# Kernel tuning notes

Hardware: AMD Instinct MI355X
Metric: run time of the kernel (lower is better)

The kernel has to match this reference:

```python
import jax, jax.numpy as jnp
from jax import lax

D_MODEL = 1024
BATCH = 4
SEQ = 4096
DEPTH = 2
DEC_BATCH = 128
DEC_SEQ = 1
PAST_LEN = 8192

N_MIXERS = 2
HEAD_DIM = 64
RWKV_HEADS = D_MODEL // HEAD_DIM
DECAY_LORA = 64
AAA_LORA = 64
GATE_LORA = 128
N_MIX_VEC = 6
ATT_HEADS = D_MODEL // HEAD_DIM
KV_HEADS = 4
GROUP = ATT_HEADS // KV_HEADS
WINDOW = 128
ATT_BLOCK = 128
ROPE_DIM = HEAD_DIM // 4
ROPE_THETA = 500000.0
D_FF = 4 * D_MODEL
N_RWKV = (DEPTH + N_MIXERS - 1) // N_MIXERS
N_ATTN = DEPTH // N_MIXERS
NORM_EPS = 1e-6
LNX_EPS = 64e-5
N_ADA = 6


def rms_norm(x, g):
    xf = x.astype(jnp.float32)
    y = xf * lax.rsqrt(jnp.mean(xf * xf, axis=-1, keepdims=True) + NORM_EPS)
    return (y * g.astype(jnp.float32)).astype(x.dtype)


def ada_params(c, w, b):
    m = jax.nn.silu(c) @ w + b
    m = m.reshape(c.shape[0], N_ADA, 1, D_MODEL)
    return [m[:, i] for i in range(N_ADA)]


def pre_norm(x, g, shift, scale):
    return rms_norm(x, g) * (1 + scale) + shift


def rope_partial(x, pos):
    half = ROPE_DIM // 2
    inv_freq = ROPE_THETA ** (-jnp.arange(half, dtype=jnp.float32) / half)
    ang = pos.astype(jnp.float32)[:, None] * inv_freq[None, :]
    cos = jnp.cos(ang)[:, None, :]
    sin = jnp.sin(ang)[:, None, :]
    xf = x[..., :ROPE_DIM].astype(jnp.float32)
    x1, x2 = xf[..., :half], xf[..., half:]
    rot = jnp.concatenate([x1 * cos - x2 * sin, x2 * cos + x1 * sin], axis=-1).astype(x.dtype)
    return jnp.concatenate([rot, x[..., ROPE_DIM:]], axis=-1)


def sink_softmax(scores, sink):
    s = sink[:, :, None, None]
    m = jnp.maximum(jnp.max(scores, axis=-1, keepdims=True), s)
    p = jnp.exp(scores - m)
    return p / (jnp.sum(p, axis=-1, keepdims=True) + jnp.exp(s - m))


def sq_relu_mlp(h, w_up, w_down):
    return jnp.square(jax.nn.relu(h @ w_up)) @ w_down


def wkv7_step(state, inp):
    r_t, w_t, k_t, v_t, a_t, b_t = inp
    sa = jnp.einsum('bhij,bhj->bhi', state, a_t)
    state = (state * w_t[:, :, None, :] + sa[..., None] * b_t[:, :, None, :]
             + v_t[..., None] * k_t[:, :, None, :])
    y = jnp.einsum('bhij,bhj->bhi', state, r_t)
    return state, y


def rwkv7_time_mix(h, shift_prev, wkv_prev, mix, w_r, w_k, w_v, w_o, w0, w1, w2,
                   a0, a1, a2, g1, g2, k_k, k_a, r_k, lnx_g, lnx_b):
    B, S, D = h.shape
    H, N = RWKV_HEADS, HEAD_DIM
    f32 = jnp.float32
    prev = jnp.concatenate([shift_prev[:, None, :].astype(h.dtype), h[:, :-1]], axis=1)
    xx = prev - h
    xr, xw, xk, xv, xa, xg = [h + xx * mix[i] for i in range(N_MIX_VEC)]
    r = xr @ w_r
    k = xk @ w_k
    v = xv @ w_v
    w = -jax.nn.softplus(-(w0 + jnp.tanh(xw @ w1) @ w2)) - 0.5
    a = jax.nn.sigmoid(a0 + (xa @ a1) @ a2)
    g = jax.nn.sigmoid(xg @ g1) @ g2
    heads = lambda t: t.reshape(B, S, H, N).astype(f32)
    kk = heads(k * k_k)
    kk = kk / jnp.maximum(jnp.sqrt(jnp.sum(kk * kk, axis=-1, keepdims=True)), 1e-12)
    k = k * (1 + (a - 1) * k_a)
    r_h, k_h, v_h, a_h = heads(r), heads(k), heads(v), heads(a)
    decay = jnp.exp(-jnp.exp(heads(w)))
    seq_first = lambda t: jnp.moveaxis(t, 1, 0)
    xs = tuple(seq_first(t) for t in (r_h, decay, k_h, v_h, -kk, kk * a_h))
    state, y = lax.scan(wkv7_step, wkv_prev.astype(f32), xs)
    y = jnp.moveaxis(y, 0, 1)
    mu = jnp.mean(y, axis=-1, keepdims=True)
    var = jnp.mean(jnp.square(y - mu), axis=-1, keepdims=True)
    y = ((y - mu) * lax.rsqrt(var + LNX_EPS) * lnx_g.astype(f32).reshape(H, N)
         + lnx_b.astype(f32).reshape(H, N))
    bonus = jnp.sum(r_h * k_h * r_k.astype(f32), axis=-1, keepdims=True) * v_h
    out = ((y + bonus).reshape(B, S, D).astype(h.dtype) * g) @ w_o
    return out, h[:, -1], state.astype(wkv_prev.dtype)


def qkv_proj(h, w_qkv, b_qkv, pos):
    B, S, _ = h.shape
    qkv = h @ w_qkv + b_qkv
    nq, nk = ATT_HEADS * HEAD_DIM, KV_HEADS * HEAD_DIM
    q = qkv[..., :nq].reshape(B, S, ATT_HEADS, HEAD_DIM)
    k = qkv[..., nq:nq + nk].reshape(B, S, KV_HEADS, HEAD_DIM)
    v = qkv[..., nq + nk:].reshape(B, S, KV_HEADS, HEAD_DIM)
    return rope_partial(q, pos), rope_partial(k, pos), v


def swa_prompt(h, w_qkv, b_qkv, w_o, sink):
    B, S, _ = h.shape
    pos = jnp.arange(S, dtype=jnp.int32)
    q, k, v = qkv_proj(h, w_qkv, b_qkv, pos)
    nb = S // ATT_BLOCK
    qb = q.reshape(B, nb, ATT_BLOCK, KV_HEADS, GROUP, HEAD_DIM)
    kb = k.reshape(B, nb, ATT_BLOCK, KV_HEADS, HEAD_DIM)
    vb = v.reshape(B, nb, ATT_BLOCK, KV_HEADS, HEAD_DIM)

    def with_prev(t):
        prev = jnp.concatenate([jnp.zeros_like(t[:, :1]), t[:, :-1]], axis=1)
        return jnp.concatenate([prev, t], axis=2)

    kw, vw = with_prev(kb), with_prev(vb)
    scores = jnp.einsum('bnqkgd,bnskd->bnkgqs', qb, kw,
                        preferred_element_type=jnp.float32) * (HEAD_DIM ** -0.5)
    blk = jnp.arange(nb, dtype=jnp.int32)[:, None, None]
    qpos = blk * ATT_BLOCK + jnp.arange(ATT_BLOCK, dtype=jnp.int32)[None, :, None]
    kpos = (blk - 1) * ATT_BLOCK + jnp.arange(2 * ATT_BLOCK, dtype=jnp.int32)[None, None, :]
    mask = (kpos <= qpos) & (kpos >= qpos - WINDOW) & (kpos >= 0)
    scores = jnp.where(mask[None, :, None, None], scores, -jnp.inf)
    probs = sink_softmax(scores, sink.astype(jnp.float32).reshape(KV_HEADS, GROUP)).astype(h.dtype)
    o = jnp.einsum('bnkgqs,bnskd->bnqkgd', probs, vw).reshape(B, S, ATT_HEADS * HEAD_DIM)
    w_keep = min(WINDOW, S)
    return o @ w_o, k[:, S - w_keep:], v[:, S - w_keep:]


def swa_sample(h, k_buf, v_buf, w_qkv, b_qkv, w_o, sink):
    B, S, _ = h.shape
    W = k_buf.shape[1]
    qpos = PAST_LEN + jnp.arange(S, dtype=jnp.int32)
    q, k, v = qkv_proj(h, w_qkv, b_qkv, qpos)
    k_all = jnp.concatenate([k_buf.astype(k.dtype), k], axis=1)
    v_all = jnp.concatenate([v_buf.astype(v.dtype), v], axis=1)
    kpos = jnp.concatenate([PAST_LEN - W + jnp.arange(W, dtype=jnp.int32), qpos])
    mask = (kpos[None, :] <= qpos[:, None]) & (kpos[None, :] >= qpos[:, None] - WINDOW)
    qg = q.reshape(B, S, KV_HEADS, GROUP, HEAD_DIM)
    scores = jnp.einsum('bqkgd,bskd->bkgqs', qg, k_all,
                        preferred_element_type=jnp.float32) * (HEAD_DIM ** -0.5)
    scores = jnp.where(mask, scores, -jnp.inf)
    probs = sink_softmax(scores, sink.astype(jnp.float32).reshape(KV_HEADS, GROUP)).astype(h.dtype)
    o = jnp.einsum('bkgqs,bskd->bqkgd', probs, v_all).reshape(B, S, ATT_HEADS * HEAD_DIM)
    return o @ w_o, k_all[:, S:], v_all[:, S:]


def setup_inputs(seed: int = 0) -> dict:
    key = jax.random.key(seed)
    ks = iter(jax.random.split(key, 64))
    f32 = jnp.float32

    def nrm(shape, scale):
        return jax.random.normal(next(ks), shape, f32) * scale

    def uni(shape, lo, hi):
        return jax.random.uniform(next(ks), shape, f32, lo, hi)

    D, H, N = D_MODEL, RWKV_HEADS, HEAD_DIM
    w_buf = min(WINDOW, PAST_LEN)
    qkv_out = (ATT_HEADS + 2 * KV_HEADS) * HEAD_DIM
    return {
        'x_prompt': nrm((BATCH, SEQ, D), 1.0),
        'x_sample': nrm((DEC_BATCH, DEC_SEQ, D), 1.0),
        'c_prompt': nrm((BATCH, D), 1.0),
        'c_sample': nrm((DEC_BATCH, D), 1.0),
        'state_wkv': nrm((N_RWKV, DEC_BATCH, H, N, N), 0.3),
        'state_shift': nrm((N_RWKV, DEC_BATCH, D), 1.0),
        'cache_k': nrm((N_ATTN, DEC_BATCH, w_buf, KV_HEADS, HEAD_DIM), 1.0),
        'cache_v': nrm((N_ATTN, DEC_BATCH, w_buf, KV_HEADS, HEAD_DIM), 1.0),
        'norm1_g': 1.0 + nrm((DEPTH, D), 0.05),
        'norm2_g': 1.0 + nrm((DEPTH, D), 0.05),
        'ada_w': nrm((DEPTH, D, N_ADA * D), 0.5 * D ** -0.5),
        'ada_b': nrm((DEPTH, N_ADA * D), 0.02),
        'mlp_up': nrm((DEPTH, D, D_FF), D ** -0.5),
        'mlp_down': nrm((DEPTH, D_FF, D), D_FF ** -0.5),
        'final_g': 1.0 + nrm((D,), 0.05),
        'rw_mix': uni((N_RWKV, N_MIX_VEC, D), 0.0, 1.0),
        'rw_wr': nrm((N_RWKV, D, D), D ** -0.5),
        'rw_wk': nrm((N_RWKV, D, D), D ** -0.5),
        'rw_wv': nrm((N_RWKV, D, D), D ** -0.5),
        'rw_wo': nrm((N_RWKV, D, D), D ** -0.5),
        'rw_w0': uni((N_RWKV, D), -6.0, 1.0),
        'rw_w1': nrm((N_RWKV, D, DECAY_LORA), D ** -0.5),
        'rw_w2': nrm((N_RWKV, DECAY_LORA, D), 0.5 * DECAY_LORA ** -0.5),
        'rw_a0': nrm((N_RWKV, D), 0.5),
        'rw_a1': nrm((N_RWKV, D, AAA_LORA), D ** -0.5),
        'rw_a2': nrm((N_RWKV, AAA_LORA, D), 0.5 * AAA_LORA ** -0.5),
        'rw_g1': nrm((N_RWKV, D, GATE_LORA), D ** -0.5),
        'rw_g2': nrm((N_RWKV, GATE_LORA, D), GATE_LORA ** -0.5),
        'rw_kk': 0.85 + nrm((N_RWKV, D), 0.05),
        'rw_ka': 1.0 + nrm((N_RWKV, D), 0.05),
        'rw_rk': nrm((N_RWKV, H, N), 0.1),
        'rw_lnx_g': 1.0 + nrm((N_RWKV, D), 0.05),
        'rw_lnx_b': nrm((N_RWKV, D), 0.02),
        'at_wqkv': nrm((N_ATTN, D, qkv_out), D ** -0.5),
        'at_bqkv': nrm((N_ATTN, qkv_out), 0.02),
        'at_wo': nrm((N_ATTN, ATT_HEADS * HEAD_DIM, D), (ATT_HEADS * HEAD_DIM) ** -0.5),
        'at_sink': nrm((N_ATTN, ATT_HEADS), 1.0),
    }


def reference(x_prompt, x_sample, c_prompt, c_sample, state_wkv, state_shift, cache_k, cache_v,
              norm1_g, norm2_g, ada_w, ada_b, mlp_up, mlp_down, final_g,
              rw_mix, rw_wr, rw_wk, rw_wv, rw_wo, rw_w0, rw_w1, rw_w2, rw_a0, rw_a1, rw_a2,
              rw_g1, rw_g2, rw_kk, rw_ka, rw_rk, rw_lnx_g, rw_lnx_b,
              at_wqkv, at_bqkv, at_wo, at_sink):
    xp, xs = x_prompt, x_sample
    bp = xp.shape[0]
    wkv_p, wkv_s, sh_p, sh_s = [], [], [], []
    k_p, k_s, v_p, v_s = [], [], [], []
    for i in range(DEPTH):
        mp = ada_params(c_prompt, ada_w[i], ada_b[i])
        ms = ada_params(c_sample, ada_w[i], ada_b[i])
        hp = pre_norm(xp, norm1_g[i], mp[0], mp[1])
        hs = pre_norm(xs, norm1_g[i], ms[0], ms[1])
        j = i // N_MIXERS
        if i % N_MIXERS == 0:
            prm = (rw_mix[j], rw_wr[j], rw_wk[j], rw_wv[j], rw_wo[j], rw_w0[j], rw_w1[j], rw_w2[j],
                   rw_a0[j], rw_a1[j], rw_a2[j], rw_g1[j], rw_g2[j], rw_kk[j], rw_ka[j], rw_rk[j],
                   rw_lnx_g[j], rw_lnx_b[j])
            zero_shift = jnp.zeros((bp, D_MODEL), hp.dtype)
            zero_wkv = jnp.zeros((bp, RWKV_HEADS, HEAD_DIM, HEAD_DIM), hp.dtype)
            op, shift_new_p, wkv_new_p = rwkv7_time_mix(hp, zero_shift, zero_wkv, *prm)
            os_, shift_new_s, wkv_new_s = rwkv7_time_mix(hs, state_shift[j], state_wkv[j], *prm)
            sh_p.append(shift_new_p)
# ... rest of the reference not shown
```

## Files before the change

kernel.hip:

```cpp
#include <hip/hip_runtime.h>
#include <hip/hip_cooperative_groups.h>
#include <cstdio>
namespace cg = cooperative_groups;

typedef unsigned short u16;
typedef __attribute__((ext_vector_type(8))) short bf16x8;
typedef __attribute__((ext_vector_type(4))) float f32x4;

constexpr int NP = 16384, MROWS = 16512, MPAD = 16640;
constexpr int NTHR = 512;
constexpr size_t MEG = 1048576;
constexpr int LDH = 1088, LDU = 4160;

constexpr size_t O_Y = 0, O_WKVP = 16908288, O_WKVS = 17170432, O_SHP = 25559040, O_SHS = 25563136,
                 O_KP = 25694208, O_KS = 25825280, O_VP = 30019584, O_VS = 30150656;

constexpr size_t WT_WR = 0, WT_WK = WT_WR + 1024 * LDH, WT_WV = WT_WK + 1024 * LDH, WT_WO = WT_WV + 1024 * LDH,
                 WT_W1 = WT_WO + 1024 * LDH, WT_A1 = WT_W1 + 64 * LDH, WT_G1 = WT_A1 + 64 * LDH, WT_W2 = WT_G1 + 128 * LDH,
                 WT_A2 = WT_W2 + 65536, WT_G2 = WT_A2 + 65536, WT_UP0 = WT_G2 + 131072, WT_DN0 = WT_UP0 + 4096 * LDH,
                 WT_QKV = WT_DN0 + 1024 * LDU, WT_WO1 = WT_QKV + 1536 * LDH, WT_UP1 = WT_WO1 + 1024 * LDH,
                 WT_DN1 = WT_UP1 + 4096 * LDH, WT_END = WT_DN1 + 1024 * LDU;
constexpr size_t WS_WT = 0;
constexpr size_t WS_H = WS_WT + WT_END * 2;
constexpr size_t WS_ZR = WS_H + (size_t)MPAD * LDH * 2;
// ... 6 lines not shown
constexpr size_t RSZ = (size_t)MROWS * 1024 * 2;
constexpr size_t S_ADAWT = WS_S, S_SILUC = S_ADAWT + (size_t)2 * 6144 * LDH * 2;
constexpr size_t S_R = WS_S, S_K = S_R + RSZ, S_V = S_K + RSZ, S_EW = S_V + RSZ, S_A = S_EW + RSZ,
                 S_WH = S_A + RSZ, S_AH = S_WH + (size_t)MPAD * 64 * 2, S_GH = S_AH + (size_t)MPAD * 64 * 2,
                 S_RW_END = S_GH + (size_t)MPAD * 128 * 2;
constexpr size_t S_UP = WS_S;
constexpr size_t S_Q = WS_S, S_O = S_Q + (size_t)MPAD * 1024 * 2, S_KB = S_O + (size_t)MPAD * LDH * 2,
                 S_VT = S_KB + (size_t)MPAD * 256 * 2;
constexpr size_t WS_END = S_RW_END;
static_assert(S_UP + (size_t)MPAD * LDU * 2 <= WS_END, "up fits");
static_assert(S_VT + (size_t)16 * 64 * 4096 * 2 <= WS_END, "attn fits");
static_assert(WS_END <= 282000000, "ws fits sum of inputs");

constexpr int LDS_ROW = 144;
constexpr int LDS_A_BYTES = 256 * LDS_ROW;
constexpr int LDS_B_BYTES = 128 * LDS_ROW;
constexpr int LDS_STAGE = LDS_A_BYTES + LDS_B_BYTES;
constexpr int LDS_BYTES = 147456;

struct Params {
  const float *x_prompt, *x_sample, *c_prompt, *c_sample, *state_wkv, *state_shift, *cache_k, *cache_v;
  const float *norm1_g, *norm2_g, *ada_w, *ada_b, *mlp_up, *mlp_down, *final_g;
  const float *rw_mix, *rw_wr, *rw_wk, *rw_wv, *rw_wo, *rw_w0, *rw_w1, *rw_w2, *rw_a0, *rw_a1, *rw_a2, *rw_g1, *rw_g2,
      *rw_kk, *rw_ka, *rw_rk, *rw_lnx_g, *rw_lnx_b;
  const float *at_wqkv, *at_bqkv, *at_wo, *at_sink;
  float* out;
  char* ws;
};

__device__ __forceinline__ u16 f2bf(float f) {
  unsigned u = __float_as_uint(f);
  u += 0x7fffu + ((u >> 16) & 1u);
  return (u16)(u >> 16);
}
__device__ __forceinline__ float bf2f(u16 h) { return __uint_as_float(((unsigned)h) << 16); }
__device__ __forceinline__ float bflo(unsigned w) { return __uint_as_float(w << 16); }
__device__ __forceinline__ float bfhi(unsigned w) { return __uint_as_float(w & 0xffff0000u); }
__device__ __forceinline__ unsigned pack2(float a, float b) {
  unsigned r;
  asm volatile("v_cvt_pk_bf16_f32 %0, %1, %2" : "=v"(r) : "v"(a), "v"(b));
  return r;
}
__device__ __forceinline__ uint2 pack4(f32x4 v) { return uint2{pack2(v[0], v[1]), pack2(v[2], v[3])}; }
__device__ __forceinline__ float h2f(u16 h) { return (float)__builtin_bit_cast(_Float16, h); }
__device__ __forceinline__ u16 f2h(float f) { return __builtin_bit_cast(u16, (_Float16)f); }
__device__ __forceinline__ float sigmoidf_(float x) { return 1.f / (1.f + __expf(-x)); }

template <int CTRL>
__device__ __forceinline__ float dppf(float x) {
  return __int_as_float(__builtin_amdgcn_update_dpp(0, __float_as_int(x), CTRL, 0xf, 0xf, true));
}
__device__ __forceinline__ float rowsum16(float x) {
  x += dppf<0xB1>(x);
  x += dppf<0x4E>(x);
  x += dppf<0x124>(x);
  x += dppf<0x128>(x);
  return x;
}
__device__ __forceinline__ float rowmax16(float x) {
  x = fmaxf(x, dppf<0xB1>(x));
  x = fmaxf(x, dppf<0x4E>(x));
  x = fmaxf(x, dppf<0x124>(x));
  x = fmaxf(x, dppf<0x128>(x));
  return x;
}
__device__ __forceinline__ float wavesum(float x) {
#pragma unroll
  for (int o = 32; o > 0; o >>= 1) x += __shfl_xor(x, o);
  return x;
}
__device__ __forceinline__ float wavemax(float x) {
#pragma unroll
  for (int o = 32; o > 0; o >>= 1) x = fmaxf(x, __shfl_xor(x, o));
  return x;
}
__device__ __forceinline__ int bidx_of(int row) { return row < NP ? (row >> 12) : (4 + row - NP); }

#define XB_TMO      128
#define XB_XCNT(j)  (256  + 64 * (j))
#define XB_XSUB(j)  (1280 + 64 * (j))
#define XB_XGEN(j)  (2304 + 64 * (j))
#define XB_TOP      3328
#define XB_TOPGEN   3392
#define XCD_BAR_WORDS 3456
#define XB_SPIN_CAP (1u << 22)
#define LAS __attribute__((address_space(3)))
__device__ __forceinline__ unsigned xb_ld(unsigned* p) { return __hip_atomic_load(p, __ATOMIC_RELAXED, __HIP_MEMORY_SCOPE_AGENT); }
__device__ __forceinline__ unsigned xb_add(unsigned* p, unsigned v) { return __hip_atomic_fetch_add(p, v, __ATOMIC_RELAXED, __HIP_MEMORY_SCOPE_AGENT); }
__device__ __forceinline__ unsigned xb_xcc_id() { return (unsigned)__builtin_amdgcn_s_getreg((3 << 11) | 20) & 0xFu; }
#define XB_SPIN(cond, bar) do { unsigned _sp = 0; while (cond) { __builtin_amdgcn_s_sleep(1); \
    if ((++_sp & 255u) == 0u) { if (xb_ld(&(bar)[XB_TMO])) break; if (_sp > XB_SPIN_CAP) { atomicAdd(&(bar)[XB_TMO], 1u); break; } } } } while (0)
struct XcdBarrier {
  unsigned* bar;
  unsigned x;
  volatile LAS unsigned* st;
};
__device__ __forceinline__ XcdBarrier xcd_barrier_post(unsigned* bar, volatile LAS unsigned* st) {
  XcdBarrier b;
  b.bar = bar;
  b.x = xb_xcc_id();
  b.st = st;
  if (threadIdx.x == 0) (void)xb_add(&bar[XB_XCNT(b.x)], 1u);
  return b;
}
__device__ __forceinline__ void xcd_barrier_complete(unsigned* bar, unsigned x, unsigned& nloc, unsigned& nx) {
  const unsigned G = gridDim.x * gridDim.y * gridDim.z;
  unsigned sum, cnt, mine, sp = 0u;
  for (;;) {
    sum = 0u; cnt = 0u; mine = 0u;
#pragma unroll
    for (unsigned j = 0; j < 16; ++j) {
      const unsigned c = xb_ld(&bar[XB_XCNT(j)]);
      sum += c;
      cnt += (c > 0u) ? 1u : 0u;
      mine = (j == x) ? c : mine;
    }
    if (sum == G) break;
    __builtin_amdgcn_s_sleep(1);
    if ((++sp & 255u) == 0u) {
      if (xb_ld(&bar[XB_TMO])) break;
      if (sp > XB_SPIN_CAP) { atomicAdd(&bar[XB_TMO], 1u); break; }
    }
  }
  nloc = mine > 0u ? mine : 1u;
  nx = cnt > 0u ? cnt : 1u;
}
__device__ __forceinline__ void xcd_barrier(const XcdBarrier& b) {
  asm volatile("s_waitcnt vmcnt(0)" ::: "memory");
  __syncthreads();
  if (threadIdx.x == 0) {
    unsigned* bar = b.bar;
    __builtin_amdgcn_s_waitcnt(0);
    unsigned nloc = b.st[0], nx = b.st[1];
    if (nloc == 0u) { xcd_barrier_complete(bar, b.x, nloc, nx); b.st[0] = nloc; b.st[1] = nx; }
    const unsigned old = xb_add(&bar[XB_XSUB(b.x)], 1u);
    const unsigned gen = old / nloc;
    if (old + 1u == (gen + 1u) * nloc) {
      __builtin_amdgcn_fence(__ATOMIC_RELEASE, "agent");
      asm volatile("s_waitcnt vmcnt(0)" ::: "memory");
      const unsigned og = xb_add(&bar[XB_TOP], 1u);
      const unsigned tg = og / nx;
      if (og + 1u == (tg + 1u) * nx) xb_add(&bar[XB_TOPGEN], 1u);
      else XB_SPIN(xb_ld(&bar[XB_TOPGEN]) == tg, bar);
      __builtin_amdgcn_fence(__ATOMIC_ACQUIRE, "agent");
      xb_add(&bar[XB_XGEN(b.x)], 1u);
      asm volatile("s_waitcnt vmcnt(0)" ::: "memory");
    } else {
      XB_SPIN(xb_ld(&bar[XB_XGEN(b.x)]) == gen, bar);
      __builtin_amdgcn_fence(__ATOMIC_ACQUIRE, "agent");
      asm volatile("s_waitcnt vmcnt(0)" ::: "memory");
    }
  }
  __syncthreads();
}

#define BAR_SYNC() do { asm volatile("s_waitcnt lgkmcnt(0)" ::: "memory"); __builtin_amdgcn_s_barrier(); asm volatile("" ::: "memory"); } while (0)

__device__ __forceinline__ unsigned mix2(unsigned h, unsigned p, float m0, float m1) {
  float h0 = bflo(h), h1 = bfhi(h), p0 = bflo(p), p1 = bfhi(p);
  return pack2(h0 + (p0 - h0) * m0, h1 + (p1 - h1) * m1);
}

template <bool MIX, class Epi>
__device__ __forceinline__ void gemm_tile(const u16* __restrict__ A, int lda, const float* __restrict__ mixv,
                                          const u16* __restrict__ Bt, int ldb, int N, int K, int m0, int n0, char* lds, Epi&& epi) {
  const int tid = threadIdx.x, lane = tid & 63, w = tid >> 6;
  const int nk = K >> 6;
  if (w >= 4) {
    const int pt = tid - 256, kc = pt & 7, pr = pt >> 3;
    const u16* Ab = A + (size_t)m0 * lda + (size_t)pr * lda + kc * 8;
    int poff[8];
#pragma unroll
    for (int i = 0; i < 8; ++i) {
      poff[i] = 0;
      if (MIX) {
        const int row = m0 + pr + 32 * i;
        const int prow = row < NP ? ((row & 4095) ? row - 1 : MPAD) : (row < MROWS ? row + 128 : MPAD);
        poff[i] = prow * LDH + kc * 8;
      }
    }
    bool bv[4];
    const u16* bp[4];
#pragma unroll
    for (int j = 0; j < 4; ++j) {
      const int n = n0 + pr + 32 * j;
      bv[j] = n < N;
      bp[j] = Bt + (size_t)(bv[j] ? n : 0) * ldb + kc * 8;
    }
    struct RSet {
      uint4 ra[8], rp[8], rb[4];
      float4 mx0, mx1;
    };
    RSet SA, SB;
    auto gload = [&](RSet& S, int kt) {
      const int ko = kt * 64;
#pragma unroll
      for (int i = 0; i < 8; ++i) {
        S.ra[i] = *(const uint4*)(Ab + (size_t)(32 * i) * lda + ko);
        if (MIX) S.rp[i] = *(const uint4*)(A + poff[i] + ko);
      }
      if (MIX) {
        S.mx0 = *(const float4*)(mixv + ko + kc * 8);
        S.mx1 = *(const float4*)(mixv + ko + kc * 8 + 4);
      }
#pragma unroll
      for (int j = 0; j < 4; ++j) {
        uint4 z = {0u, 0u, 0u, 0u};
        if (bv[j]) z = *(const uint4*)(bp[j] + ko);
        S.rb[j] = z;
      }
    };
    auto lstore = [&](RSet& S, int s) {
      char* base = lds + s * LDS_STAGE + pr * LDS_ROW + kc * 16;
#pragma unroll
      for (int i = 0; i < 8; ++i) {
        uint4 v = S.ra[i];
        if (MIX) {
          v.x = mix2(S.ra[i].x, S.rp[i].x, S.mx0.x, S.mx0.y);
          v.y = mix2(S.ra[i].y, S.rp[i].y, S.mx0.z, S.mx0.w);
          v.z = mix2(S.ra[i].z, S.rp[i].z, S.mx1.x, S.mx1.y);
          v.w = mix2(S.ra[i].w, S.rp[i].w, S.mx1.z, S.mx1.w);
        }
        *(uint4*)(base + (32 * i) * LDS_ROW) = v;
      }
#pragma unroll
      for (int j = 0; j < 4; ++j) *(uint4*)(base + LDS_A_BYTES + (32 * j) * LDS_ROW) = S.rb[j];
    };
    if constexpr (!MIX) {
      gload(SB, 0);
      if (nk > 1) gload(SA, 1);
      lstore(SB, 0);
      if (nk > 2) gload(SB, 2);
      BAR_SYNC();
#pragma unroll 1
      for (int kt = 0; kt < nk; kt += 2) {
        if (kt + 1 < nk) {
          lstore(SA, 1);
          if (kt + 3 < nk) gload(SA, kt + 3);
        }
        BAR_SYNC();
        if (kt + 1 < nk) {
          if (kt + 2 < nk) {
            lstore(SB, 0);
            if (kt + 4 < nk) gload(SB, kt + 4);
          }
          BAR_SYNC();
        }
      }
    } else {
      gload(SA, 0);
      lstore(SA, 0);
      if (nk > 1) gload(SA, 1);
      BAR_SYNC();
#pragma unroll 1
      for (int kt = 0; kt < nk; ++kt) {
        if (kt + 1 < nk) {
          lstore(SA, (kt + 1) & 1);
          if (kt + 2 < nk) gload(SA, kt + 2);
        }
        BAR_SYNC();
      }
    }
  } else {
    const int wm = w >> 1, wn = w & 1, lr = lane & 15, lg = lane >> 4;
    f32x4 acc[8][4];
#pragma unroll
    for (int i = 0; i < 8; ++i)
#pragma unroll
      for (int j = 0; j < 4; ++j) acc[i][j] = f32x4{0.f, 0.f, 0.f, 0.f};
    BAR_SYNC();
#pragma unroll 1
    for (int kt = 0; kt < nk; ++kt) {
      const char* sa = lds + (kt & 1) * LDS_STAGE + (wm * 128 + lr) * LDS_ROW + lg * 16;
      const char* sb = lds + (kt & 1) * LDS_STAGE + LDS_A_BYTES + (wn * 64 + lr) * LDS_ROW + lg * 16;
      bf16x8 bq[2][4], aq[3];
#pragma unroll
      for (int ni = 0; ni < 4; ++ni) bq[0][ni] = *(const bf16x8*)(sb + ni * 16 * LDS_ROW);
      aq[0] = *(const bf16x8*)(sa);
      aq[1] = *(const bf16x8*)(sa + 16 * LDS_ROW);
#pragma unroll
      for (int ni = 0; ni < 4; ++ni) bq[1][ni] = *(const bf16x8*)(sb + ni * 16 * LDS_ROW + 64);
#pragma unroll
      for (int st = 0; st < 16; ++st) {
        if (st + 2 < 16) aq[(st + 2) % 3] = *(const bf16x8*)(sa + ((st + 2) & 7) * 16 * LDS_ROW + ((st + 2) >> 3) * 64);
#pragma unroll
        for (int ni = 0; ni < 4; ++ni)
          acc[st & 7][ni] = __builtin_amdgcn_mfma_f32_16x16x32_bf16(bq[st >> 3][ni], aq[st % 3], acc[st & 7][ni], 0, 0, 0);
        __builtin_amdgcn_sched_barrier(0);
      }
      BAR_SYNC();
    }
    epi(acc, wm, wn, lr, lg);
  }
}

constexpr int LDS_STAGE2 = 2 * LDS_A_BYTES;
template <class Epi>
__device__ __forceinline__ void gemm_tile256(const u16* __restrict__ A, int lda, const u16* __restrict__ Bt, int ldb, int K, int m0,
                                             int n0, char* lds, bool half, Epi&& epi) {
  int tid = threadIdx.x;
  asm volatile("" : "+v"(tid));
  const int lane = tid & 63, w = __builtin_amdgcn_readfirstlane(tid >> 6);
  const int wm = w >> 2, wn = w & 3, lr = lane & 15, lg = lane >> 4;
  const int kc = tid & 7, r0 = tid >> 3;
  const int nk = K >> 6;
  const u16* Ab = A + (size_t)(m0 + r0) * lda + kc * 8;
  const u16* Bb = Bt + (size_t)(n0 + r0) * ldb + kc * 8;
  struct LSet {
    uint4 ra[4], rb[4];
  };
  LSet S;
  auto gload = [&](LSet& R, int kt) {
    const int ko = kt * 64;
#pragma unroll
    for (int i = 0; i < 4; ++i) {
      R.ra[i] = *(const uint4*)(Ab + (size_t)(64 * i) * lda + ko);
      R.rb[i] = *(const uint4*)(Bb + (size_t)(64 * i) * ldb + ko);
    }
  };
  auto lstore = [&](LSet& R, int s) {
    char* base = lds + s * LDS_STAGE2 + r0 * LDS_ROW + kc * 16;
#pragma unroll
    for (int i = 0; i < 4; ++i) {
      *(uint4*)(base + (64 * i) * LDS_ROW) = R.ra[i];
      *(uint4*)(base + LDS_A_BYTES + (64 * i) * LDS_ROW) = R.rb[i];
    }
  };
  f32x4 acc[8][4];
#pragma unroll
  for (int i = 0; i < 8; ++i)
#pragma unroll
    for (int j = 0; j < 4; ++j) acc[i][j] = f32x4{0.f, 0.f, 0.f, 0.f};
  gload(S, 0);
  lstore(S, 0);
  BAR_SYNC();
#pragma unroll 1
  for (int kt = 0; kt < nk; ++kt) {
    gload(S, kt + 1 < nk ? kt + 1 : kt);
    const char* sa = lds + (kt & 1) * LDS_STAGE2 + (wm * 128 + lr) * LDS_ROW + lg * 16;
    const char* sb = lds + (kt & 1) * LDS_STAGE2 + LDS_A_BYTES + (wn * 64 + lr) * LDS_ROW + lg * 16;
    if (!(half && wm == 1)) {
      bf16x8 bq[4], aq[3];
#pragma unroll
      for (int ni = 0; ni < 4; ++ni) bq[ni] = *(const bf16x8*)(sb + ni * 16 * LDS_ROW);
      aq[0] = *(const bf16x8*)(sa);
      aq[1] = *(const bf16x8*)(sa + 16 * LDS_ROW);
#pragma unroll
      for (int st = 0; st < 16; ++st) {
        if (st + 2 < 16) aq[(st + 2) % 3] = *(const bf16x8*)(sa + ((st + 2) & 7) * 16 * LDS_ROW + ((st + 2) >> 3) * 64);
#pragma unroll
        for (int ni = 0; ni < 4; ++ni)
          acc[st & 7][ni] = __builtin_amdgcn_mfma_f32_16x16x32_bf16(bq[ni], aq[st % 3], acc[st & 7][ni], 0, 0, 0);
        if (st == 7) {
#pragma unroll
          for (int ni = 0; ni < 4; ++ni) bq[ni] = *(const bf16x8*)(sb + ni * 16 * LDS_ROW + 64);
        }
        __builtin_amdgcn_sched_barrier(0);
      }
    }
    lstore(S, (kt + 1) & 1);
    BAR_SYNC();
  }
  epi(acc, wm, wn, lr, lg);
}

#define EPI_FOREACH(acc, ...)                                    \
  _Pragma("unroll") for (int mi = 0; mi < 8; ++mi) {             \
    const int row = m0 + wm * 128 + mi * 16 + lr;                \
    _Pragma("unroll") for (int ni = 0; ni < 4; ++ni) {           \
      const int col0 = n0 + wn * 64 + ni * 16 + lg * 4;          \
      const f32x4 v = acc[mi][ni];                               \
      __VA_ARGS__                                                \
    }                                                            \
    __builtin_amdgcn_sched_barrier(0);                           \
  }
#define EPI_ARGS f32x4(&acc)[8][4], int wm, int wn, int lr, int lg

__device__ __forceinline__ void conv_job(const float* __restrict__ src, u16* __restrict__ dst, int K, int N, int ldk, float* tl, int rot) {
  int tid = threadIdx.x;
  asm volatile("" : "+v"(tid));
  const int tn = N >> 6, nt = (K >> 6) * tn;
  const int G = gridDim.x;
  int t = ((int)blockIdx.x + G - (rot % G)) % G;
  float v[8];
  auto ldtile = [&](int tt) {
    const int k0 = (tt / tn) << 6, n0 = (tt % tn) << 6;
#pragma unroll
    for (int i = 0; i < 8; ++i) {
      const int e = tid + 512 * i;
      v[i] = src[(size_t)(k0 + (e >> 6)) * N + n0 + (e & 63)];
    }
  };
  if (t < nt) ldtile(t);
  while (t < nt) {
    const int k0 = (t / tn) << 6, n0 = (t % tn) << 6;
#pragma unroll
    for (int i = 0; i < 8; ++i) {
      const int e = tid + 512 * i;
      tl[(e >> 6) * 65 + (e & 63)] = v[i];
    }
    const int tnx = t + G;
    if (tnx < nt) ldtile(tnx);
    __syncthreads();
    const int n = tid >> 3, kc = tid & 7;
    float f[8];
#pragma unroll
    for (int j = 0; j < 8; ++j) f[j] = tl[(kc * 8 + j) * 65 + n];
    uint4 o;
    o.x = pack2(f[0], f[1]);
    o.y = pack2(f[2], f[3]);
    o.z = pack2(f[4], f[5]);
    o.w = pack2(f[6], f[7]);
    *(uint4*)(dst + (size_t)(n0 + n) * ldk + k0 + kc * 8) = o;
    __syncthreads();
    t = tnx;
  }
}

__device__ __forceinline__ void phase0(const Params& p, char* lds) {
  float* tl = (float*)lds;
  u16* wt = (u16*)(p.ws + WS_WT);
  u16* adawt = (u16*)(p.ws + S_ADAWT);
  int rot = 0;
#define CJ(SRC, DST, K, N)            \
  conv_job(SRC, DST, K, N, ((K) == 1024 ? LDH : (K) == 4096 ? LDU : (K)), tl, rot);  \
  rot += ((K) >> 6) * ((N) >> 6);
  CJ(p.ada_w, adawt, 1024, 6144)
  CJ(p.ada_w + (size_t)1024 * 6144, adawt + (size_t)6144 * LDH, 1024, 6144)
  CJ(p.rw_wr, wt + WT_WR, 1024, 1024)
  CJ(p.rw_wk, wt + WT_WK, 1024, 1024)
  CJ(p.rw_wv, wt + WT_WV, 1024, 1024)
  CJ(p.rw_wo, wt + WT_WO, 1024, 1024)
  CJ(p.rw_w1, wt + WT_W1, 1024, 64)
  CJ(p.rw_a1, wt + WT_A1, 1024, 64)
  CJ(p.rw_g1, wt + WT_G1, 1024, 128)
  CJ(p.rw_w2, wt + WT_W2, 64, 1024)
  CJ(p.rw_a2, wt + WT_A2, 64, 1024)
  CJ(p.rw_g2, wt + WT_G2, 128, 1024)
  CJ(p.mlp_up, wt + WT_UP0, 1024, 4096)
  CJ(p.mlp_down, wt + WT_DN0, 4096, 1024)
  CJ(p.at_wqkv, wt + WT_QKV, 1024, 1536)
  CJ(p.at_wo, wt + WT_WO1, 1024, 1024)
  CJ(p.mlp_up + (size_t)4 * MEG, wt + WT_UP1, 1024, 4096)
  CJ(p.mlp_down + (size_t)4 * MEG, wt + WT_DN1, 4096, 1024)
#undef CJ
  const int gtid = blockIdx.x * NTHR + threadIdx.x, gsz = gridDim.x * NTHR;
  u16* siluc = (u16*)(p.ws + S_SILUC);
  for (int i = gtid; i < 256 * 1024; i += gsz) {
    int row = i >> 10, col = i & 1023;
    float c = 0.f;
    if (row < 4) c = p.c_prompt[row * 1024 + col];
    else if (row < 132) c = p.c_sample[(row - 4) * 1024 + col];
    siluc[i] = f2bf(c * sigmoidf_(c));
  }
  u16* hs = (u16*)(p.ws + WS_HS);
  for (int i = gtid; i < 128 * 1024; i += gsz) hs[(size_t)(i >> 10) * LDH + (i & 1023)] = f2bf(p.state_shift[i]);
  u16* zr = (u16*)(p.ws + WS_ZR);
  for (int i = gtid; i < LDH; i += gsz) zr[i] = 0;
  float2* tab = (float2*)(p.ws + WS_TAB);
  for (int i = gtid; i < 4097 * 8; i += gsz) {
    int pi = i >> 3, f = i & 7;
    float pos = pi < 4096 ? (float)pi : 8192.f;
    float inv = f == 0 ? 1.0f : f == 1 ? 0.1939227432012558f : f == 2 ? 0.03760603070259094f : f == 3 ? 0.007292664609849453f
              : f == 4 ? 0.0014142135623842478f : f == 5 ? 0.00027424818836152554f : f == 6 ? 5.318296098266728e-05f
              : 1.0313386155758053e-05f;
    float ang = pos * inv;
    double t = (double)ang * 0.15915494309189535;
    t -= rint(t);
    float fr = (float)t;
    tab[i] = make_float2(__builtin_amdgcn_cosf(fr), __builtin_amdgcn_sinf(fr));
  }
}

__device__ __forceinline__ void phase_ada(const Params& p, char* lds) {
  const u16* siluc = (const u16*)(p.ws + S_SILUC);
  const u16* adawt = (const u16*)(p.ws + S_ADAWT);
  float* mod = (float*)(p.ws + WS_MOD);
  for (int t = blockIdx.x; t < 96; t += gridDim.x) {
    const int layer = t / 48, nt = t % 48;
    const int m0 = 0, n0 = nt * 128;
    const float* bias = p.ada_b + layer * 6144;
    float* mo = mod + (size_t)layer * 132 * 6144;
    gemm_tile<false>(siluc, 1024, nullptr, adawt + (size_t)layer * 6144 * LDH, LDH, 6144, 1024, m0, n0, lds, [&](EPI_ARGS) {
      EPI_FOREACH(acc, if (row < 132) {
        const float4 b4 = *(const float4*)(bias + col0);
        *(float4*)(mo + (size_t)row * 6144 + col0) = make_float4(v[0] + b4.x, v[1] + b4.y, v[2] + b4.z, v[3] + b4.w);
      })
    });
  }
}

__device__ __forceinline__ void phase_norm(const Params& p, int layer, int which, bool from_input, bool shift_out) {
  const int lane = threadIdx.x & 63, w = threadIdx.x >> 6;
  const float* mod = (const float*)(p.ws + WS_MOD);
  u16* H = (u16*)(p.ws + WS_H);
  const float* g = (which ? p.norm2_g : p.norm1_g) + layer * 1024;
  const int nw = gridDim.x * 8;
  auto xrow = [&](int row) {
    return from_input ? (row < NP ? p.x_prompt + (size_t)row * 1024 : p.x_sample + (size_t)(row - NP) * 1024)
                      : (const float*)p.out + (size_t)row * 1024;
  };
  float4 gg[4];
#pragma unroll
  for (int i = 0; i < 4; ++i) gg[i] = *(const float4*)(g + lane * 4 + 256 * i);
  int row = blockIdx.x * 8 + w;
  float4 xn[4];
  if (row < MROWS) {
    const float* xr = xrow(row);
#pragma unroll
    for (int i = 0; i < 4; ++i) xn[i] = *(const float4*)(xr + lane * 4 + 256 * i);
  }
  while (row < MROWS) {
    float4 x[4];
#pragma unroll
    for (int i = 0; i < 4; ++i) x[i] = xn[i];
    const int nrow = row + nw;
    if (nrow < MROWS) {
      const float* xr = xrow(nrow);
#pragma unroll
      for (int i = 0; i < 4; ++i) xn[i] = *(const float4*)(xr + lane * 4 + 256 * i);
    }
    const int bi = bidx_of(row);
    const float* mb = mod + ((size_t)layer * 132 + bi) * 6144;
    const float* sh = mb + (which ? 3 : 0) * 1024;
    const float* sc = mb + (which ? 4 : 1) * 1024;
    float4 s4[4], c4[4];
#pragma unroll
    for (int i = 0; i < 4; ++i) {
      s4[i] = *(const float4*)(sh + lane * 4 + 256 * i);
      c4[i] = *(const float4*)(sc + lane * 4 + 256 * i);
    }
    float ss = 0.f;
#pragma unroll
    for (int i = 0; i < 4; ++i) ss += x[i].x * x[i].x + x[i].y * x[i].y + x[i].z * x[i].z + x[i].w * x[i].w;
    ss = wavesum(ss);
    const float rs = rsqrtf(ss * (1.f / 1024.f) + 1e-6f);
    const bool so = shift_out && (row >= NP || (row & 4095) == 4095);
    float* sop = row >= NP ? p.out + O_SHS + (size_t)(row - NP) * 1024 : p.out + O_SHP + (size_t)(row >> 12) * 1024;
#pragma unroll
    for (int i = 0; i < 4; ++i) {
      const int c = lane * 4 + 256 * i;
      float4 h;
      h.x = x[i].x * rs * gg[i].x * (1.f + c4[i].x) + s4[i].x;
      h.y = x[i].y * rs * gg[i].y * (1.f + c4[i].y) + s4[i].y;
      h.z = x[i].z * rs * gg[i].z * (1.f + c4[i].z) + s4[i].z;
      h.w = x[i].w * rs * gg[i].w * (1.f + c4[i].w) + s4[i].w;
      uint2 pk;
      pk.x = pack2(h.x, h.y);
      pk.y = pack2(h.z, h.w);
      *(uint2*)(H + (size_t)row * LDH + c) = pk;
      if (so) *(float4*)(sop + c) = h;
      if (from_input && row >= NP) *(float4*)(p.out + (size_t)row * 1024 + c) = x[i];
    }
    row = nrow;
  }
}

__device__ __forceinline__ void phase_final(const Params& p) {
  const int lane = threadIdx.x & 63, w = threadIdx.x >> 6;
  const int nw = gridDim.x * 8;
  for (int row = blockIdx.x * 8 + w; row < MROWS; row += nw) {
    float* xr = p.out + (size_t)row * 1024;
    float4 x[4];
    float ss = 0.f;
#pragma unroll
    for (int i = 0; i < 4; ++i) {
      x[i] = *(const float4*)(xr + lane * 4 + 256 * i);
      ss += x[i].x * x[i].x + x[i].y * x[i].y + x[i].z * x[i].z + x[i].w * x[i].w;
    }
    ss = wavesum(ss);
    const float rs = rsqrtf(ss * (1.f / 1024.f) + 1e-6f);
#pragma unroll
    for (int i = 0; i < 4; ++i) {
      const int c = lane * 4 + 256 * i;
      float4 gg = *(const float4*)(p.final_g + c);
      float4 h;
      h.x = x[i].x * rs * gg.x;
      h.y = x[i].y * rs * gg.y;
      h.z = x[i].z * rs * gg.z;
      h.w = x[i].w * rs * gg.w;
      *(float4*)(xr + c) = h;
    }
  }
}

__device__ __forceinline__ void phase_rwkv_proj(const Params& p, char* lds) {
  const u16* H = (const u16*)(p.ws + WS_H);
  const u16* wt = (const u16*)(p.ws + WS_WT);
  u16* R = (u16*)(p.ws + S_R);
  u16* Kk = (u16*)(p.ws + S_K);
  u16* V = (u16*)(p.ws + S_V);
  u16* WH = (u16*)(p.ws + S_WH);
  u16* AH = (u16*)(p.ws + S_AH);
  u16* GH = (u16*)(p.ws + S_GH);
  for (int t = blockIdx.x; t < 65 * 27; t += gridDim.x) {
    const int mt = t / 27, j = t % 27;
    const int m0 = mt * 256;
    int kind, n0, N, mixi;
    const u16* Bt;
    if (j < 8) { kind = 0; n0 = j * 128; N = 1024; mixi = 0; Bt = wt + WT_WR; }
    else if (j < 16) { kind = 1; n0 = (j - 8) * 128; N = 1024; mixi = 2; Bt = wt + WT_WK; }
    else if (j < 24) { kind = 2; n0 = (j - 16) * 128; N = 1024; mixi = 3; Bt = wt + WT_WV; }
    else if (j == 24) { kind = 3; n0 = 0; N = 64; mixi = 1; Bt = wt + WT_W1; }
    else if (j == 25) { kind = 4; n0 = 0; N = 64; mixi = 4; Bt = wt + WT_A1; }
    else { kind = 5; n0 = 0; N = 128; mixi = 5; Bt = wt + WT_G1; }
    gemm_tile<true>(H, LDH, p.rw_mix + mixi * 1024, Bt, LDH, N, 1024, m0, n0, lds, [&](EPI_ARGS) {
      u16* dst = kind == 0 ? R : kind == 1 ? Kk : kind == 2 ? V : kind == 3 ? WH : kind == 4 ? AH : GH;
      const int ld = kind < 3 ? 1024 : (kind == 5 ? 128 : 64);
      EPI_FOREACH(acc, if (row < MROWS && col0 < ld) {
        f32x4 o = v;
        if (kind == 3) {
          _Pragma("unroll") for (int q = 0; q < 4; ++q) o[q] = 1.f - 2.f / (__expf(2.f * v[q]) + 1.f);
        } else if (kind == 5) {
          _Pragma("unroll") for (int q = 0; q < 4; ++q) o[q] = sigmoidf_(v[q]);
        }
        *(uint2*)(dst + (size_t)row * ld + col0) = pack4(o);
      })
    });
  }
}

__device__ __forceinline__ void phase_rwkv_lora2(const Params& p, char* lds) {
  const u16* wt = (const u16*)(p.ws + WS_WT);
  const u16* WH = (const u16*)(p.ws + S_WH);
  const u16* AH = (const u16*)(p.ws + S_AH);
  u16* EW = (u16*)(p.ws + S_EW);
  u16* Aa = (u16*)(p.ws + S_A);
  for (int t = blockIdx.x; t < 65 * 16; t += gridDim.x) {
    const int mt = t >> 4, j = t & 15;
    const int m0 = mt * 256, n0 = (j & 7) * 128;
    const bool isw = j < 8;
    gemm_tile<false>(isw ? WH : AH, 64, nullptr, wt + (isw ? WT_W2 : WT_A2), 64, 1024, 64, m0, n0, lds, [&](EPI_ARGS) {
      const float* b0 = isw ? p.rw_w0 : p.rw_a0;
      EPI_FOREACH(acc, if (row < MROWS) {
        const float4 b4 = *(const float4*)(b0 + col0);
        const float s0 = sigmoidf_(v[0] + b4.x), s1 = sigmoidf_(v[1] + b4.y), s2 = sigmoidf_(v[2] + b4.z), s3 = sigmoidf_(v[3] + b4.w);
        if (isw) {
          const float c = 0.6065306597126334f;
          uint2 o;
          o.x = (unsigned)f2h(c * s0) | ((unsigned)f2h(c * s1) << 16);
          o.y = (unsigned)f2h(c * s2) | ((unsigned)f2h(c * s3) << 16);
          *(uint2*)(EW + (size_t)row * 1024 + col0) = o;
        } else {
          uint2 o;
          o.x = pack2(s0, s1);
          o.y = pack2(s2, s3);
          *(uint2*)(Aa + (size_t)row * 1024 + col0) = o;
        }
      })
    });
  }
}

constexpr int RING_TS = 344;
constexpr int RING_BUF = 16 * RING_TS;

__device__ __forceinline__ void phase_scan(const Params& p, char* lds) {
  const int tid = threadIdx.x, lane = tid & 63, w = tid >> 6;
  const u16* R = (const u16*)(p.ws + S_R);
  const u16* Kk = (const u16*)(p.ws + S_K);
  const u16* V = (const u16*)(p.ws + S_V);
  const u16* EW = (const u16*)(p.ws + S_EW);
  const u16* Aa = (const u16*)(p.ws + S_A);
  u16* Y = (u16*)(p.ws + WS_H);
  float* RK = (float*)(p.ws + WS_RK);
// ... 627 lines not shown
```

Measured before the change: 2.419 ms.

## Use direct global-to-LDS loads with four-stage pipeline in 256-tile GEMM

Replaces the register-staged global load plus LDS store in gemm_tile256 with global_load_lds DMA into LDS. It uses a four-stage ring of 32-wide K slices with an XOR-swizzled layout and vmcnt-based waits. The aim is to cut VGPR pressure and the store instructions, and to keep more loads in flight so memory latency is hidden. The change needs more LDS (128KB for the stages) and halves the K depth per barrier, so each iteration pays relatively more barrier overhead.

After: 2.316 ms. -4.3%, faster.

```diff
diff --git a/kernel.hip b/kernel.hip
--- a/kernel.hip
+++ b/kernel.hip
@@ -332,65 +332,58 @@
   asm volatile("" : "+v"(tid));
   const int lane = tid & 63, w = __builtin_amdgcn_readfirstlane(tid >> 6);
   const int wm = w >> 2, wn = w & 3, lr = lane & 15, lg = lane >> 4;
-  const int kc = tid & 7, r0 = tid >> 3;
-  const int nk = K >> 6;
-  const u16* Ab = A + (size_t)(m0 + r0) * lda + kc * 8;
-  const u16* Bb = Bt + (size_t)(n0 + r0) * ldb + kc * 8;
-  struct LSet {
-    uint4 ra[4], rb[4];
-  };
-  LSet S;
-  auto gload = [&](LSet& R, int kt) {
-    const int ko = kt * 64;
-#pragma unroll
-    for (int i = 0; i < 4; ++i) {
-      R.ra[i] = *(const uint4*)(Ab + (size_t)(64 * i) * lda + ko);
-      R.rb[i] = *(const uint4*)(Bb + (size_t)(64 * i) * ldb + ko);
-    }
-  };
-  auto lstore = [&](LSet& R, int s) {
-    char* base = lds + s * LDS_STAGE2 + r0 * LDS_ROW + kc * 16;
-#pragma unroll
-    for (int i = 0; i < 4; ++i) {
-      *(uint4*)(base + (64 * i) * LDS_ROW) = R.ra[i];
-      *(uint4*)(base + LDS_A_BYTES + (64 * i) * LDS_ROW) = R.rb[i];
-    }
+  const int nk = K >> 5;
+  const int drow = lane >> 2, dch = (lane & 3) ^ ((lane >> 4) & 3);
+  const u16* As0 = A + (size_t)(m0 + w * 16 + drow) * lda + dch * 8;
+  const u16* As1 = A + (size_t)(m0 + (w + 8) * 16 + drow) * lda + dch * 8;
+  const u16* Bs0 = Bt + (size_t)(n0 + w * 16 + drow) * ldb + dch * 8;
+  const u16* Bs1 = Bt + (size_t)(n0 + (w + 8) * 16 + drow) * ldb + dch * 8;
+  auto dma = [&](int kt, int stg) __attribute__((always_inline)) {
+    char* sbase = lds + stg * 32768;
+    const int ko = kt * 32;
+    __builtin_amdgcn_global_load_lds((const unsigned*)(As0 + ko), (unsigned*)(sbase + w * 1024), 16, 0, 0);
+    __builtin_amdgcn_global_load_lds((const unsigned*)(As1 + ko), (unsigned*)(sbase + (w + 8) * 1024), 16, 0, 0);
+    __builtin_amdgcn_global_load_lds((const unsigned*)(Bs0 + ko), (unsigned*)(sbase + 16384 + w * 1024), 16, 0, 0);
+    __builtin_amdgcn_global_load_lds((const unsigned*)(Bs1 + ko), (unsigned*)(sbase + 16384 + (w + 8) * 1024), 16, 0, 0);
   };
   f32x4 acc[8][4];
 #pragma unroll
   for (int i = 0; i < 8; ++i)
 #pragma unroll
     for (int j = 0; j < 4; ++j) acc[i][j] = f32x4{0.f, 0.f, 0.f, 0.f};
-  gload(S, 0);
-  lstore(S, 0);
+  const int swz = (lg ^ ((lr >> 2) & 3)) * 16;
+  const int aoff = (wm * 128 + lr) * 64 + swz, boff = 16384 + (wn * 64 + lr) * 64 + swz;
+  const bool skipm = half && wm == 1;
+  dma(0, 0);
+  dma(nk > 1 ? 1 : nk - 1, 1);
+  dma(nk > 2 ? 2 : nk - 1, 2);
+  asm volatile("s_waitcnt vmcnt(8)" ::: "memory");
   BAR_SYNC();
 #pragma unroll 1
   for (int kt = 0; kt < nk; ++kt) {
-    gload(S, kt + 1 < nk ? kt + 1 : kt);
-    const char* sa = lds + (kt & 1) * LDS_STAGE2 + (wm * 128 + lr) * LDS_ROW + lg * 16;
-    const char* sb = lds + (kt & 1) * LDS_STAGE2 + LDS_A_BYTES + (wn * 64 + lr) * LDS_ROW + lg * 16;
-    if (!(half && wm == 1)) {
+    dma(kt + 3 < nk ? kt + 3 : nk - 1, (kt + 3) & 3);
+    if (!skipm) {
+      const char* sa = lds + (kt & 3) * 32768 + aoff;
+      const char* sb = lds + (kt & 3) * 32768 + boff;
       bf16x8 bq[4], aq[3];
 #pragma unroll
-      for (int ni = 0; ni < 4; ++ni) bq[ni] = *(const bf16x8*)(sb + ni * 16 * LDS_ROW);
+      for (int ni = 0; ni < 4; ++ni) bq[ni] = *(const bf16x8*)(sb + ni * 1024);
       aq[0] = *(const bf16x8*)(sa);
-      aq[1] = *(const bf16x8*)(sa + 16 * LDS_ROW);
-#pragma unroll
-      for (int st = 0; st < 16; ++st) {
-        if (st + 2 < 16) aq[(st + 2) % 3] = *(const bf16x8*)(sa + ((st + 2) & 7) * 16 * LDS_ROW + ((st + 2) >> 3) * 64);
+      aq[1] = *(const bf16x8*)(sa + 1024);
+#pragma unroll
+      for (int st = 0; st < 8; ++st) {
+        if (st + 2 < 8) aq[(st + 2) % 3] = *(const bf16x8*)(sa + (st + 2) * 1024);
 #pragma unroll
         for (int ni = 0; ni < 4; ++ni)
-          acc[st & 7][ni] = __builtin_amdgcn_mfma_f32_16x16x32_bf16(bq[ni], aq[st % 3], acc[st & 7][ni], 0, 0, 0);
-        if (st == 7) {
-#pragma unroll
-          for (int ni = 0; ni < 4; ++ni) bq[ni] = *(const bf16x8*)(sb + ni * 16 * LDS_ROW + 64);
-        }
+          acc[st][ni] = __builtin_amdgcn_mfma_f32_16x16x32_bf16(bq[ni], aq[st % 3], acc[st][ni], 0, 0, 0);
         __builtin_amdgcn_sched_barrier(0);
       }
     }
-    lstore(S, (kt + 1) & 1);
+    asm volatile("s_waitcnt vmcnt(8)" ::: "memory");
     BAR_SYNC();
   }
+  asm volatile("s_waitcnt vmcnt(0)" ::: "memory");
+  BAR_SYNC();
   epi(acc, wm, wn, lr, lg);
 }
 
```
